# Performance work log

Hardware: AMD Instinct MI355X
Metric: run time of the kernel (lower is better)

The kernel has to match this reference:

```python
"""Hybrid bidirectional encoder layer applied to two request groups with shared weights.
Per layer: RMSNorm -> one combined input projection whose columns are split between two parallel
head groups (A: chunked spatial-gating MLP, B: mixture of dilated sliding-window attentions with ALiBi,
combined by softmax denominators) -> per-group RMSNorm -> concat -> one output projection -> residual;
RMSNorm -> 4-head cross-attention into 256 memory tokens -> residual;
RMSNorm -> gated MLP with centred depthwise conv (width 3) -> residual. Final RMSNorm.
Inputs: x_prompt (BATCH,SEQ,D_MODEL), x_sample (DEC_BATCH,DEC_SEQ,D_MODEL),
mem_prompt (BATCH,N_MEM,D_MODEL), mem_sample (DEC_BATCH,N_MEM,D_MODEL), per-layer weights stacked on a leading DEPTH axis.
Outputs: (y_prompt (BATCH,SEQ,D_MODEL), y_sample (DEC_BATCH,DEC_SEQ,D_MODEL)).
"""
import jax, jax.numpy as jnp
from jax import lax


D_MODEL = 4096
BATCH = 1
SEQ = 16384
DEPTH = 1
DEC_BATCH = 8
DEC_SEQ = 2048

HEAD_DIM = 128
A_HEADS = 16
A_WIDTH = A_HEADS * HEAD_DIM
CHUNK = 128
B_HEADS = 16
B_WIDTH = B_HEADS * HEAD_DIM
DILATION_PATTERNS = ((128, 1), (512, 4), (2048, 16))
MIX_WIDTH = A_WIDTH + B_WIDTH
IN_WIDTH = 2 * A_WIDTH + 3 * B_WIDTH
N_MEM = 256
X_HEADS = 4
X_WIDTH = X_HEADS * HEAD_DIM
D_FF = 11008
CONV_WIDTH = 3
EPS = 1e-6
NEG = -1e30


def rmsnorm(x, g):
    xf = x.astype(jnp.float32)
    y = xf * lax.rsqrt(jnp.mean(xf * xf, axis=-1, keepdims=True) + EPS)
    return (y * g.astype(jnp.float32)).astype(x.dtype)


def layernorm(x, g, b):
    xf = x.astype(jnp.float32)
    mu = jnp.mean(xf, axis=-1, keepdims=True)
    var = jnp.mean(jnp.square(xf - mu), axis=-1, keepdims=True)
    y = (xf - mu) * lax.rsqrt(var + EPS)
    return (y * g.astype(jnp.float32) + b.astype(jnp.float32)).astype(x.dtype)


def alibi_slopes(n_heads):
    return jnp.exp2(-8.0 * jnp.arange(1, n_heads + 1, dtype=jnp.float32) / n_heads)


def spatial_gating(z, ln_g, ln_b, w_s, b_s):
    u, v = jnp.split(z, 2, axis=-1)
    v = layernorm(v, ln_g, ln_b)
    B, S, _ = v.shape
    v = v.reshape(B, S // CHUNK, CHUNK, A_HEADS, HEAD_DIM)
    mixed = jnp.einsum('gts,bcsge->bctge', w_s, v) + b_s.T[None, None, :, :, None]
    return u * mixed.reshape(B, S, A_WIDTH)


def dilated_window_attention(q, k, v, slopes, window, dilation):
    B, S, H, E = q.shape
    half = (window // 2) // dilation
    blk = half
    unit = dilation * blk
    Sp = -(-S // unit) * unit
    nb = Sp // unit
    pad = ((0, 0), (0, Sp - S), (0, 0), (0, 0))

    def to_blocks(a):
        return jnp.pad(a, pad).reshape(B, nb, blk, dilation, H, E)

    def with_neighbours(a):
        ap = jnp.pad(a, ((0, 0), (1, 1)) + ((0, 0),) * (a.ndim - 2))
        return jnp.concatenate([ap[:, :-2], ap[:, 1:-1], ap[:, 2:]], axis=2)

    qb = to_blocks(q).astype(jnp.float32)
    kb = with_neighbours(to_blocks(k)).astype(jnp.float32)
    vb = with_neighbours(to_blocks(v)).astype(jnp.float32)
    valid = (jnp.arange(Sp) < S).reshape(1, nb, blk, dilation)
    kvalid = with_neighbours(valid)

    s = jnp.einsum('bnirhe,bnjrhe->bnrhij', qb, kb) * (HEAD_DIM ** -0.5)
    dist = jnp.abs(jnp.arange(3 * blk)[None, :] - blk - jnp.arange(blk)[:, None])
    bias = -slopes[:, None, None] * (dist * dilation).astype(jnp.float32)
    mask = (dist <= half)[None, None, None, None] & kvalid.transpose(0, 1, 3, 2)[:, :, :, None, None, :]
    s = jnp.where(mask, s + bias, NEG)
    m = jnp.max(s, axis=-1, keepdims=True)
    p = jnp.exp(s - m)
    den = jnp.sum(p, axis=-1, keepdims=True)
    o = jnp.einsum('bnrhij,bnjrhe->bnirhe', p / den, vb)
    lse = (m + jnp.log(den))[..., 0]
    o = o.reshape(B, Sp, H, E)[:, :S]
    lse = lse.transpose(0, 1, 4, 2, 3).reshape(B, Sp, H)[:, :S]
    return o, lse


def dilated_attention_mixture(q, k, v):
    slopes = alibi_slopes(B_HEADS)
    outs, lses = [], []
    for window, dilation in DILATION_PATTERNS:
        o, lse = dilated_window_attention(q, k, v, slopes, window, dilation)
        outs.append(o)
        lses.append(lse)
    w = jax.nn.softmax(jnp.stack(lses, axis=0), axis=0)
    o = jnp.einsum('pbsh,pbshe->bshe', w, jnp.stack(outs, axis=0))
    return o.astype(q.dtype)


def memory_cross_attention(h, mem, mem_g, w_xq, w_xkv, w_xo):
    B, S, _ = h.shape
    q = (h @ w_xq).reshape(B, S, X_HEADS, HEAD_DIM)
    kv = (rmsnorm(mem, mem_g) @ w_xkv).reshape(B, mem.shape[1], 2, X_HEADS, HEAD_DIM)
    k, v = kv[:, :, 0], kv[:, :, 1]
    s = jnp.einsum('bshe,bnhe->bhsn', q.astype(jnp.float32), k.astype(jnp.float32)) * (HEAD_DIM ** -0.5)
    p = jax.nn.softmax(s, axis=-1)
    o = jnp.einsum('bhsn,bnhe->bshe', p, v.astype(jnp.float32)).astype(h.dtype)
    return o.reshape(B, S, X_WIDTH) @ w_xo


def conv_gated_ffn(h, w_up, conv_w, conv_b, w_down):
    S = h.shape[1]
    z = h @ w_up
    r = CONV_WIDTH // 2
    zp = jnp.pad(z, ((0, 0), (r, r), (0, 0)))
    z = sum(zp[:, i:i + S] * conv_w[i] for i in range(CONV_WIDTH)) + conv_b
    gate, val = jnp.split(z, 2, axis=-1)
    return (jax.nn.silu(gate) * val) @ w_down


def encoder_layer(x, mem, norm_mix_g, w_in, sg_ln_g, sg_ln_b, sg_w, sg_b, grp_a_g, grp_b_g, w_out,
                  norm_x_g, mem_norm_g, w_xq, w_xkv, w_xo, norm_ffn_g, w_up, conv_w, conv_b, w_down):
    B, S, _ = x.shape
    h = rmsnorm(x, norm_mix_g)
    proj = h @ w_in
    za = proj[..., :2 * A_WIDTH]
    qkv = proj[..., 2 * A_WIDTH:].reshape(B, S, 3, B_HEADS, HEAD_DIM)
    a_out = spatial_gating(jax.nn.gelu(za), sg_ln_g, sg_ln_b, sg_w, sg_b)
    b_out = dilated_attention_mixture(qkv[:, :, 0], qkv[:, :, 1], qkv[:, :, 2]).reshape(B, S, B_WIDTH)
    mixed = jnp.concatenate([rmsnorm(a_out, grp_a_g), rmsnorm(b_out, grp_b_g)], axis=-1)
    x = x + mixed @ w_out
    x = x + memory_cross_attention(rmsnorm(x, norm_x_g), mem, mem_norm_g, w_xq, w_xkv, w_xo)
    x = x + conv_gated_ffn(rmsnorm(x, norm_ffn_g), w_up, conv_w, conv_b, w_down)
    return x


def setup_inputs(seed: int = 0) -> dict:
    key = jax.random.key(seed)
    ks = jax.random.split(key, 24)
    f32 = jnp.float32

    def nrm(k, shape, scale):
        return jax.random.normal(k, shape, f32) * scale

    def gain(k, shape):
        return 1.0 + 0.01 * jax.random.normal(k, shape, f32)

    L = DEPTH
    return {
        'x_prompt': nrm(ks[0], (BATCH, SEQ, D_MODEL), 1.0),
        'x_sample': nrm(ks[1], (DEC_BATCH, DEC_SEQ, D_MODEL), 1.0),
        'mem_prompt': nrm(ks[2], (BATCH, N_MEM, D_MODEL), 1.0),
        'mem_sample': nrm(ks[3], (DEC_BATCH, N_MEM, D_MODEL), 1.0),
        'norm_mix_g': gain(ks[4], (L, D_MODEL)),
        'w_in': nrm(ks[5], (L, D_MODEL, IN_WIDTH), D_MODEL ** -0.5),
        'sg_ln_g': gain(ks[6], (L, A_WIDTH)),
        'sg_ln_b': nrm(ks[7], (L, A_WIDTH), 0.01),
        'sg_w': nrm(ks[8], (L, A_HEADS, CHUNK, CHUNK), CHUNK ** -0.5),
        'sg_b': gain(ks[9], (L, A_HEADS, CHUNK)),
        'grp_a_g': gain(ks[10], (L, A_WIDTH)),
        'grp_b_g': gain(ks[11], (L, B_WIDTH)),
        'w_out': nrm(ks[12], (L, MIX_WIDTH, D_MODEL), MIX_WIDTH ** -0.5),
        'norm_x_g': gain(ks[13], (L, D_MODEL)),
        'mem_norm_g': gain(ks[14], (L, D_MODEL)),
        'w_xq': nrm(ks[15], (L, D_MODEL, X_WIDTH), D_MODEL ** -0.5),
        'w_xkv': nrm(ks[16], (L, D_MODEL, 2 * X_WIDTH), D_MODEL ** -0.5),
        'w_xo': nrm(ks[17], (L, X_WIDTH, D_MODEL), X_WIDTH ** -0.5),
        'norm_ffn_g': gain(ks[18], (L, D_MODEL)),
        'w_up': nrm(ks[19], (L, D_MODEL, 2 * D_FF), D_MODEL ** -0.5),
        'conv_w': nrm(ks[20], (L, CONV_WIDTH, 2 * D_FF), CONV_WIDTH ** -0.5),
        'conv_b': nrm(ks[21], (L, 2 * D_FF), 0.01),
        'w_down': nrm(ks[22], (L, D_FF, D_MODEL), D_FF ** -0.5),
        'final_g': gain(ks[23], (D_MODEL,)),
    }


def reference(x_prompt, x_sample, mem_prompt, mem_sample, norm_mix_g, w_in, sg_ln_g, sg_ln_b, sg_w, sg_b,
              grp_a_g, grp_b_g, w_out, norm_x_g, mem_norm_g, w_xq, w_xkv, w_xo, norm_ffn_g, w_up,
              conv_w, conv_b, w_down, final_g):
    layer_params = (norm_mix_g, w_in, sg_ln_g, sg_ln_b, sg_w, sg_b, grp_a_g, grp_b_g, w_out,
                    norm_x_g, mem_norm_g, w_xq, w_xkv, w_xo, norm_ffn_g, w_up, conv_w, conv_b, w_down)

    def run(x, mem):
        for l in range(DEPTH):
            x = encoder_layer(x, mem, *[p[l] for p in layer_params])
        return rmsnorm(x, final_g)

    y_prompt = run(x_prompt, mem_prompt)
    y_sample = run(x_sample, mem_sample)
    return (y_prompt, y_sample)
```

## Files before the change

### kernel.hip

```cpp
#include <hip/hip_runtime.h>
#include <cstdio>
#include <cstdint>
namespace pg8 {
#define PG8_LAS __attribute__((address_space(3)))
typedef unsigned short bf16_t;
typedef short bf16x8 __attribute__((ext_vector_type(8)));
typedef float f32x4 __attribute__((ext_vector_type(4)));
typedef unsigned u32x4 __attribute__((ext_vector_type(4)));
constexpr int BM = 256, BK = 64, HALF = 128, HTB = HALF * BK * 2  , STAGE_BYTES = 8 * HTB, NXCD = 8, WGM = 8;

__host__ __device__ __forceinline__ int lds_byte(int r, int c) { const int st = (r >> 4) * 2 + (c >> 5), rr = r & 15, cc = c & 31, ob = rr * 64 + cc * 2; return st * 1024 + (ob ^ (((ob >> 9) & 1) << 5)); }
__host__ __device__ __forceinline__ void stage_rc(int b, int& R, int& C) { const int st = b / 1024, sb = b % 1024, swz = sb ^ (((sb >> 9) & 1) << 5); R = (st >> 1) * 16 + swz / 64; C = (st & 1) * 32 + (swz % 64) / 2; }
__host__ __device__ __forceinline__ int perm32(int rho) { const int n = rho >> 4, i = rho & 15; return 8 * (i >> 2) + 4 * n + (i & 3); }

struct Unit { int pm, pn; };
struct Gemm { const bf16_t* A; const bf16_t* Bt; int M, N, K; };

struct StaticOrder {
    int nM, nN, nwg, G, c;
    __host__ __device__ void init(int M, int N, int G_, int c_) { nM = M / BM; nN = N / BM; nwg = nM * nN; G = G_; c = c_; }
    __host__ __device__ bool next(int i, Unit& u) const {
        const long L = (long)i * G + c; if (L >= nwg) return false;
        int wgid = (int)L; { const int q = nwg / NXCD, r = nwg % NXCD, xcd = wgid % NXCD, off = wgid / NXCD; wgid = (xcd < r ? xcd * (q + 1) : r * (q + 1) + (xcd - r) * q) + off; }
        const int nig = WGM * nN, gid = wgid / nig, fm = gid * WGM, gsz = (nM - fm) < WGM ? (nM - fm) : WGM;
// ... 2 lines not shown
    __device__ __forceinline__ void a_ready(const Unit&) const {}
    __device__ __forceinline__ void done(const Unit&) const {}
};

typedef float f32x2 __attribute__((ext_vector_type(2)));
typedef __bf16 bf16x2v __attribute__((ext_vector_type(2)));
__device__ __forceinline__ unsigned cvt_pk_bf16(float lo, float hi) { const f32x2 v = {lo, hi}; return __builtin_bit_cast(unsigned, __builtin_convertvector(v, bf16x2v)); }
__device__ __forceinline__ float gelu_tanh(float x) {
    const float t = x * (1.0f + 0.044715f * x * x) * (-2.3022082f);
    return x * __builtin_amdgcn_rcpf(1.0f + __builtin_amdgcn_exp2f(t));
}
struct EpiInProj {
    static constexpr bool PERM = true, AFTER_DRAIN = false;
    bf16_t* O; int ldc; float qscale;
    __device__ __forceinline__ void operator()(const f32x4 (&acc)[2][2][4][2], const Unit& u, int wr, int wc, int fr, int fq) const {
        const int row0 = u.pm * BM + wr * 64 + fr, col0 = u.pn * BM + wc * 32 + 8 * fq;
        const bool do_gelu = u.pn < 16; const float sc = (u.pn >= 16 && u.pn < 24) ? qscale : 1.0f;
#pragma unroll
        for (int ai = 0; ai < 2; ++ai)
#pragma unroll
            for (int m = 0; m < 4; ++m) { bf16_t* rowp = O + (size_t)(row0 + ai * HALF + m * 16) * ldc + col0;
#pragma unroll
                for (int bj = 0; bj < 2; ++bj) { f32x4 v0 = acc[ai][bj][m][0], v1 = acc[ai][bj][m][1];
                    if (do_gelu) {
#pragma unroll
                        for (int j = 0; j < 4; ++j) { v0[j] = gelu_tanh(v0[j]); v1[j] = gelu_tanh(v1[j]); } }
                    else { v0 = v0 * sc; v1 = v1 * sc; }
                    u32x4 w; w.x = cvt_pk_bf16(v0[0], v0[1]); w.y = cvt_pk_bf16(v0[2], v0[3]); w.z = cvt_pk_bf16(v1[0], v1[1]); w.w = cvt_pk_bf16(v1[2], v1[3]);
                    *(u32x4*)(rowp + bj * HALF) = w; } }
    }
};
struct EpiBf16S {
    static constexpr bool PERM = true, AFTER_DRAIN = false;
    bf16_t* O; int ldc; float scale;
    __device__ __forceinline__ void operator()(const f32x4 (&acc)[2][2][4][2], const Unit& u, int wr, int wc, int fr, int fq) const {
        const int row0 = u.pm * BM + wr * 64 + fr, col0 = u.pn * BM + wc * 32 + 8 * fq;
#pragma unroll
        for (int ai = 0; ai < 2; ++ai)
#pragma unroll
            for (int m = 0; m < 4; ++m) { bf16_t* rowp = O + (size_t)(row0 + ai * HALF + m * 16) * ldc + col0;
#pragma unroll
                for (int bj = 0; bj < 2; ++bj) { const f32x4 v0 = acc[ai][bj][m][0] * scale, v1 = acc[ai][bj][m][1] * scale;
                    u32x4 w; w.x = cvt_pk_bf16(v0[0], v0[1]); w.y = cvt_pk_bf16(v0[2], v0[3]); w.z = cvt_pk_bf16(v1[0], v1[1]); w.w = cvt_pk_bf16(v1[2], v1[3]);
                    *(u32x4*)(rowp + bj * HALF) = w; } }
    }
};
struct EpiResF32 {
    static constexpr bool PERM = false, AFTER_DRAIN = false;
    const float* base0; const float* base1; int split_pm; float* out; int ldc;
    __device__ __forceinline__ void operator()(const f32x4 (&acc)[2][2][4][2], const Unit& u, int wr, int wc, int fr, int fq) const {
        const int rowl = wr * 64 + fr, col0 = u.pn * BM + wc * 32 + 4 * fq;
        const float* bp = (u.pm < split_pm) ? base0 + (size_t)u.pm * BM * ldc : base1 + (size_t)(u.pm - split_pm) * BM * ldc;
        float* op = out + (size_t)u.pm * BM * ldc;
#pragma unroll
        for (int ai = 0; ai < 2; ++ai)
#pragma unroll
            for (int m = 0; m < 4; ++m) { const size_t off = (size_t)(rowl + ai * HALF + m * 16) * ldc + col0;
#pragma unroll
                for (int bj = 0; bj < 2; ++bj)
#pragma unroll
                    for (int n = 0; n < 2; ++n) { const f32x4 b = *(const f32x4*)(bp + off + bj * HALF + n * 16); *(f32x4*)(op + off + bj * HALF + n * 16) = b + acc[ai][bj][m][n]; } }
    }
};

template <class Epi, class Sched, bool ALIGN_EPI = false, bool SP2 = false>
__device__ __forceinline__ void gemm_phase(PG8_LAS unsigned char* lds, const Gemm g, const Sched& S, const Epi& E) {
    const int tid = threadIdx.x, wid = __builtin_amdgcn_readfirstlane(tid >> 6), lane = tid & 63, wr = wid >> 2, wc = wid & 3, fr = lane & 15, fq = lane >> 4;
    const int K = g.K, nt = K / BK;
    unsigned voffA[2], voffB[2];
#pragma unroll
    for (int i = 0; i < 2; ++i) { int R, C; stage_rc(tid * 16 + i * 8192, R, C); const int Rb = Epi::PERM ? ((R & ~31) + perm32(R & 31)) : R;
        voffA[i] = (unsigned)(R * K + C) * 2u; voffB[i] = (unsigned)(Rb * K + C) * 2u; }
    const size_t kstep = (size_t)(BK * 2);
    const size_t hstep = (size_t)HALF * K * 2;
    const size_t tstep = 2 * hstep;
    const unsigned ldsw = (unsigned)wid * 1024u;
    const int aoff = lds_byte(wr * 64 + fr, fq * 8), boff = lds_byte(wc * 32 + fr, fq * 8);
#define PG8_SA(b, h) (((b) * 2 + (h)) * HTB)
#define PG8_SB(b, h) ((4 + (b) * 2 + (h)) * HTB)
#define PG8_STAGE(bufoff, gbase, voff) do { _Pragma("unroll") for (int _i = 0; _i < 2; ++_i) \
        __builtin_amdgcn_global_load_lds((const unsigned*)((const char*)(gbase) + (voff)[_i]), (PG8_LAS unsigned*)(lds + (bufoff) + ldsw + _i * 8192), 16, 0, 0); } while (0)
#define PG8_LDA(dst, b, h) do { _Pragma("unroll") for (int m = 0; m < 4; ++m) _Pragma("unroll") for (int k = 0; k < 2; ++k) dst[m][k] = *(const PG8_LAS bf16x8*)(lds + PG8_SA(b, h) + aoff + m * 2048 + k * 1024); } while (0)
#define PG8_LDB(dst, b, h) do { _Pragma("unroll") for (int n = 0; n < 2; ++n) _Pragma("unroll") for (int k = 0; k < 2; ++k) dst[n][k] = *(const PG8_LAS bf16x8*)(lds + PG8_SB(b, h) + boff + n * 2048 + k * 1024); } while (0)
#define PG8_MMA(ai, bj, At, Bt) do { __builtin_amdgcn_s_setprio(1); _Pragma("unroll") for (int m = 0; m < 4; ++m) _Pragma("unroll") for (int n = 0; n < 2; ++n) _Pragma("unroll") for (int k = 0; k < 2; ++k) \
        acc[ai][bj][m][n] = __builtin_amdgcn_mfma_f32_16x16x32_bf16(Bt[n][k], At[m][k], acc[ai][bj][m][n], 0, 0, 0); __builtin_amdgcn_s_setprio(0); } while (0)
#define PG8_WAIT_V(n) asm volatile("s_waitcnt vmcnt(" #n ")" ::: "memory")
#define PG8_WAIT_L(n) asm volatile("s_waitcnt lgkmcnt(" #n ")" ::: "memory")
#define PG8_BAR __builtin_amdgcn_s_barrier()
#define PG8_SCHED __builtin_amdgcn_sched_barrier(0)
    Unit cur, nxt; int ui = 0;
    if (!S.next(0, cur)) return;
    f32x4 acc[2][2][4][2];
#pragma unroll
    for (int a = 0; a < 2; ++a)
#pragma unroll
        for (int b = 0; b < 2; ++b)
#pragma unroll
            for (int m = 0; m < 4; ++m)
#pragma unroll
                for (int n = 0; n < 2; ++n) acc[a][b][m][n] = (f32x4){0.f, 0.f, 0.f, 0.f};
// ... 68 lines not shown
    if constexpr (!ALIGN_EPI) { if (wr == 0) PG8_BAR; }
    PG8_BAR;
    if constexpr (Epi::AFTER_DRAIN) { E.fused(acc, cur, wr, wc, fr, fq, lds, wid, lane); S.done(cur); }
#undef PG8_SA
#undef PG8_SB
#undef PG8_STAGE
#undef PG8_LDA
#undef PG8_LDB
#undef PG8_MMA
#undef PG8_WAIT_V
#undef PG8_WAIT_L
#undef PG8_BAR
#undef PG8_SCHED
}
}

constexpr int NWAVES = 8;
constexpr int DM = 4096, MTOK = 32768, MPROMPT = 16384, SEQ_S = 2048;
constexpr int HD = 128, NHEAD = 16, AWID = 2048, BWID = 2048, INW = 10240, NMEMROWS = 2304, XW = 512, XHEADS = 4, DFF = 11008;
constexpr int QOFF = 4096, KOFF = 6144, VOFF = 8192;
constexpr float EPS = 1e-6f;
constexpr float LOG2E = 1.4426950408889634f;
constexpr float QSCALE = 0.08838834764831845f * LOG2E;

constexpr size_t MiB = 1u << 20;
constexpr size_t WS_CTL = 0, CTL_ZERO_BYTES = 1 * MiB;
constexpr size_t WS_SGW = 1 * MiB;
constexpr size_t WS_WIN = 2 * MiB, WS_WOUT = 82 * MiB, WS_WXQ = 114 * MiB, WS_WXKV = 118 * MiB, WS_WXO = 126 * MiB, WS_WUP = 130 * MiB, WS_WDN = 302 * MiB;
constexpr size_t WS_HN = 388 * MiB;
constexpr size_t WS_PROJ = 644 * MiB;
constexpr size_t WS_MEMN = 1284 * MiB;
constexpr size_t WS_KVX = 1302 * MiB;
constexpr size_t WS_END = 1307 * MiB;
constexpr size_t PJ_QX = 0, PJ_OX = 32 * MiB;
constexpr size_t PJ_Z = 0, PJ_G = 368 * MiB;
constexpr size_t OUT_OP = 0, OP_STRIDE = 128 * MiB, OUT_LSE = 384 * MiB;
constexpr int CW_BAR = 4096;

constexpr int RING_OFF = 0, RING_BYTES = 131072;
constexpr int LDSCTL_OFF = RING_BYTES, MISC_OFF = LDSCTL_OFF + 320;
constexpr int LDS_BYTES = 147456;
constexpr int IMG_PITCH = 320;

#define GAS __attribute__((address_space(1)))
#define LAS __attribute__((address_space(3)))
typedef unsigned short bf16;
typedef unsigned v4u __attribute__((ext_vector_type(4)));
typedef unsigned v2u __attribute__((ext_vector_type(2)));
typedef float f32x4 __attribute__((ext_vector_type(4)));
typedef float f32x16 __attribute__((ext_vector_type(16)));
typedef short bf16x8 __attribute__((ext_vector_type(8)));
typedef short s16x4 __attribute__((ext_vector_type(4)));
typedef GAS unsigned gu32;
#define RLX_AGENT __ATOMIC_RELAXED, __HIP_MEMORY_SCOPE_AGENT
#define LDS_WAIT() asm volatile("s_waitcnt lgkmcnt(0)" ::: "memory")
#define VM_WAIT() asm volatile("s_waitcnt vmcnt(0)" ::: "memory")
#define SBAR() __builtin_amdgcn_sched_barrier(0)
__device__ __forceinline__ unsigned pk2(float lo, float hi) { return pg8::cvt_pk_bf16(lo, hi); }
__device__ __forceinline__ float bflo(unsigned w) { return __uint_as_float(w << 16); }
__device__ __forceinline__ float bfhi(unsigned w) { return __uint_as_float(w & 0xffff0000u); }

#define XB_TMO      128
#define XB_XCNT(j)  (256  + 64 * (j))
#define XB_XSUB(j)  (1280 + 64 * (j))
#define XB_XGEN(j)  (2304 + 64 * (j))
#define XB_TOP      3328
#define XB_TOPGEN   3392
#define XCD_BAR_WORDS 3456
#define XB_SPIN_CAP (1u << 23)

// ... 149 lines not shown
#pragma unroll
        for (int d = 0; d < 4; ++d) o[d] = __builtin_amdgcn_mfma_f32_32x32x16_bf16(PK8(a[d][0], a[d][1]), s2 ? pb1 : pb0, o[d], 0, 0, 0);
    }
}

__device__ __forceinline__ void attn_store(const f32x16 (&o)[4], float l, bf16* orow, int hi) {
    const float inv = 1.0f / l;
#pragma unroll
    for (int d = 0; d < 4; ++d)
#pragma unroll
        for (int g4 = 0; g4 < 4; ++g4) { v2u w; w.x = pk2(o[d][4 * g4] * inv, o[d][4 * g4 + 1] * inv); w.y = pk2(o[d][4 * g4 + 2] * inv, o[d][4 * g4 + 3] * inv);
            *(GAS v2u*)(orow + 32 * d + 8 * g4 + 4 * hi) = w; }
}

struct Args { const float* in[24]; float* out; unsigned char* ws; int ph_lo, ph_hi; };
enum { I_XP = 0, I_XS, I_MEMP, I_MEMS, I_NMIXG, I_WIN, I_SGLNG, I_SGLNB, I_SGW, I_SGB, I_GAG, I_GBG, I_WOUT, I_NXG, I_MEMG, I_WXQ, I_WXKV, I_WXO, I_NFFNG, I_WUP, I_CONVW, I_CONVB, I_WDN, I_FING };

__global__ void __launch_bounds__(NWAVES * 64, 2) fwd_kernel(Args args) {
    extern __shared__ __attribute__((aligned(16))) unsigned char lds_raw[];
    LAS unsigned char* lds = (LAS unsigned char*)lds_raw;
    volatile LAS unsigned* MISC = (volatile LAS unsigned*)(lds + MISC_OFF);
    const int tid = threadIdx.x, lane = tid & 63, wave = __builtin_amdgcn_readfirstlane(tid >> 6);
    const int G = gridDim.x, gw = blockIdx.x * NWAVES + wave, NGW = G * NWAVES;
    unsigned char* ws = args.ws;
    gu32* ctl = (gu32*)(ws + WS_CTL);
    bf16* SGWB = (bf16*)(ws + WS_SGW);
    bf16* Win_t = (bf16*)(ws + WS_WIN); bf16* Wout_t = (bf16*)(ws + WS_WOUT); bf16* Wxq_t = (bf16*)(ws + WS_WXQ); bf16* Wxkv_t = (bf16*)(ws + WS_WXKV);
    bf16* Wxo_t = (bf16*)(ws + WS_WXO); bf16* Wup_t = (bf16*)(ws + WS_WUP); bf16* Wdn_t = (bf16*)(ws + WS_WDN);
    bf16* HN = (bf16*)(ws + WS_HN); bf16* PROJ = (bf16*)(ws + WS_PROJ); bf16* MEMN = (bf16*)(ws + WS_MEMN); bf16* KVX = (bf16*)(ws + WS_KVX);
    bf16* QX = (bf16*)(ws + WS_PROJ + PJ_QX); bf16* OX = (bf16*)(ws + WS_PROJ + PJ_OX); bf16* ZB = (bf16*)(ws + WS_PROJ + PJ_Z); bf16* GB = (bf16*)(ws + WS_PROJ + PJ_G);
    float* OUT = args.out;
    unsigned char* outb = (unsigned char*)args.out;
    float* LSE = (float*)(outb + OUT_LSE);

    for (int u = tid; u < (LDS_BYTES - LDSCTL_OFF) / 4; u += NWAVES * 64) ((LAS unsigned*)(lds + LDSCTL_OFF))[u] = 0u;
    __syncthreads();
    XcdBarrier bar = xcd_barrier_post((unsigned*)(ctl + CW_BAR), MISC + 8);
#define GRID_BAR() xcd_barrier(bar)
    const int lo = args.ph_lo, hi_ph = args.ph_hi;
#ifdef PHMASK
#define IN(k) ((PHMASK >> (k)) & 1)
#else
#define IN(k) (lo <= (k) && (k) < hi_ph)
#endif

    if (IN(0)) {
        LAS float* scr = (LAS float*)(lds + RING_OFF + wave * 16384);
        constexpr int I_1 = (DM / 64) * (INW / 32), I_2 = (DM / 64) * (DM / 32), I_3 = (DM / 64) * (XW / 32), I_4 = (DM / 64) * (2 * XW / 32), I_5 = (XW / 64) * (DM / 32),
                      I_6 = (DM / 64) * (2 * DFF / 32), I_7 = (DFF / 64) * (DM / 32);
        constexpr int NITEMS = I_1 + I_2 + I_3 + I_4 + I_5 + I_6 + I_7;
        for (int it = gw; it < NITEMS; it += NGW) {
            int r = it;
            if (r < I_1) { p0_transpose_item(args.in[I_WIN], DM, INW, Win_t, scr, r, lane); continue; } r -= I_1;
            if (r < I_2) { p0_transpose_item(args.in[I_WOUT], DM, DM, Wout_t, scr, r, lane); continue; } r -= I_2;
            if (r < I_3) { p0_transpose_item(args.in[I_WXQ], DM, XW, Wxq_t, scr, r, lane); continue; } r -= I_3;
            if (r < I_4) { p0_transpose_item(args.in[I_WXKV], DM, 2 * XW, Wxkv_t, scr, r, lane); continue; } r -= I_4;
            if (r < I_5) { p0_transpose_item(args.in[I_WXO], XW, DM, Wxo_t, scr, r, lane); continue; } r -= I_5;
            if (r < I_6) { p0_transpose_item(args.in[I_WUP], DM, 2 * DFF, Wup_t, scr, r, lane); continue; } r -= I_6;
            p0_transpose_item(args.in[I_WDN], DFF, DM, Wdn_t, scr, r, lane);
        }
        for (int i = blockIdx.x * 512 + tid; i < NHEAD * 128 * 128 / 2; i += G * 512) { const float2 v = ((const float2*)args.in[I_SGW])[i]; ((unsigned*)SGWB)[i] = pk2(v.x, v.y); }
        for (int mrow = gw; mrow < MTOK; mrow += NGW) {
            const float* xr = mrow < MPROMPT ? args.in[I_XP] + (size_t)mrow * DM : args.in[I_XS] + (size_t)(mrow - MPROMPT) * DM;
            rms_row_to_bf16(xr, args.in[I_NMIXG], HN + (size_t)mrow * DM, lane); }
        for (int mrow = gw; mrow < NMEMROWS; mrow += NGW) {
            const float* xr = mrow < 256 ? args.in[I_MEMP] + (size_t)mrow * DM : args.in[I_MEMS] + (size_t)(mrow - 256) * DM;
            rms_row_to_bf16(xr, args.in[I_MEMG], MEMN + (size_t)mrow * DM, lane); }
        GRID_BAR();
    }

    if (IN(1)) {
        { pg8::Gemm g{HN, Win_t, MTOK, INW, DM}; pg8::StaticOrder S; S.init(MTOK, INW, G, (int)blockIdx.x);
          pg8::EpiInProj E{PROJ, INW, QSCALE};
          pg8::gemm_phase<pg8::EpiInProj, pg8::StaticOrder, true, true>(lds + RING_OFF, g, S, E); }
        { pg8::Gemm g{MEMN, Wxkv_t, NMEMROWS, 2 * XW, DM}; pg8::StaticOrder S; S.init(NMEMROWS, 2 * XW, G, (int)blockIdx.x);
          pg8::EpiBf16S E{KVX, 2 * XW, 1.0f};
          pg8::gemm_phase<pg8::EpiBf16S, pg8::StaticOrder, true, true>(lds + RING_OFF, g, S, E); }
        GRID_BAR();
    }

    if (IN(2)) {
#ifndef NO_SG
        LAS float* stat_mean = (LAS float*)(lds + 81920); LAS float* stat_rstd = stat_mean + 128; LAS float* ssqL = stat_mean + 256;
        const float* lng = args.in[I_SGLNG]; const float* lnb = args.in[I_SGLNB]; const float* sgb = args.in[I_SGB]; const float* gag = args.in[I_GAG];
        for (int ck = blockIdx.x; ck < MTOK / 128; ck += G) {
            const int R0 = ck * 128;
            for (int rr = 0; rr < 16; ++rr) { const int srow = wave * 16 + rr; const GAS v4u* vp = (const GAS v4u*)(PROJ + (size_t)(R0 + srow) * INW + AWID) + lane;
                float x[32]; float sm = 0.f;
#pragma unroll
                for (int j = 0; j < 4; ++j) { const v4u w = vp[64 * j];
                    x[8 * j + 0] = bflo(w.x); x[8 * j + 1] = bfhi(w.x); x[8 * j + 2] = bflo(w.y); x[8 * j + 3] = bfhi(w.y); x[8 * j + 4] = bflo(w.z); x[8 * j + 5] = bfhi(w.z); x[8 * j + 6] = bflo(w.w); x[8 * j + 7] = bfhi(w.w); }
#pragma unroll
                for (int j = 0; j < 32; ++j) sm += x[j];
                const float mean = wave_sum(sm) * (1.f / AWID); float sq = 0.f;
#pragma unroll
                for (int j = 0; j < 32; ++j) { const float d = x[j] - mean; sq += d * d; }
                const float rstd = 1.0f / sqrtf(wave_sum(sq) * (1.f / AWID) + EPS);
                if (lane == 0) { stat_mean[srow] = mean; stat_rstd[srow] = rstd; } }
            __syncthreads();
            const int hh = wave >> 2, tb = wave & 3, c = lane & 31, hi = lane >> 5;
            float ssq = 0.f;
            for (int hp = 0; hp < 8; ++hp) {
                { const int ch32 = tid & 31, colbase = 256 * hp + 8 * ch32;
                  float gv[8], bv[8];
#pragma unroll
                  for (int j = 0; j < 8; ++j) { gv[j] = lng[colbase + j]; bv[j] = lnb[colbase + j]; }
                  LAS unsigned char* ib = lds + (ch32 >> 4) * (128 * IMG_PITCH) + 16 * (ch32 & 15);
#pragma unroll
                  for (int i = 0; i < 8; ++i) { const int srow = (tid >> 5) + 16 * i;
                      const v4u w = *(const GAS v4u*)(PROJ + (size_t)(R0 + srow) * INW + AWID + colbase);
                      const float mu = stat_mean[srow], rs = stat_rstd[srow];
                      v4u o;
                      o.x = pk2((bflo(w.x) - mu) * rs * gv[0] + bv[0], (bfhi(w.x) - mu) * rs * gv[1] + bv[1]);
                      o.y = pk2((bflo(w.y) - mu) * rs * gv[2] + bv[2], (bfhi(w.y) - mu) * rs * gv[3] + bv[3]);
                      o.z = pk2((bflo(w.z) - mu) * rs * gv[4] + bv[4], (bfhi(w.z) - mu) * rs * gv[5] + bv[5]);
                      o.w = pk2((bflo(w.w) - mu) * rs * gv[6] + bv[6], (bfhi(w.w) - mu) * rs * gv[7] + bv[7]);
                      *(LAS v4u*)(ib + srow * IMG_PITCH) = o; } }
                __syncthreads();
                { int lz = lane; asm volatile("" : "+v"(lz)); const int c = lz & 31, hi = lz >> 5;
// ... 10 lines not shown
                  const unsigned rb = (unsigned)(uintptr_t)(lds + hh * (128 * IMG_PITCH)) + (unsigned)((8 * hi + ((lz & 15) >> 2)) * IMG_PITCH + 32 * ((lz >> 4) & 1) + 8 * (lz & 3));
#pragma unroll
                  for (int ks = 0; ks < 8; ++ks) {
                      s16x4 a[4][2];
#pragma unroll
                      for (int d = 0; d < 4; ++d)
#pragma unroll
                          for (int tt = 0; tt < 2; ++tt) a[d][tt] = tr_read(rb + (unsigned)((16 * ks + 4 * tt) * IMG_PITCH + 64 * d));
                      LDS_WAIT(); SBAR();
#pragma unroll
                      for (int d = 0; d < 4; ++d) acc[d] = __builtin_amdgcn_mfma_f32_32x32x16_bf16(PK8(a[d][0], a[d][1]), wf[ks], acc[d], 0, 0, 0);
                  }
                  const float bs = sgb[g * 128 + t];
                  const bf16* urow = PROJ + (size_t)(R0 + t) * INW + g * 128 + 4 * hi;
                  bf16* orow = HN + (size_t)(R0 + t) * DM + g * 128 + 4 * hi;
#pragma unroll
                  for (int d = 0; d < 4; ++d)
#pragma unroll
                      for (int g4 = 0; g4 < 4; ++g4) { const v2u uu = *(const GAS v2u*)(urow + 32 * d + 8 * g4);
                          const float a0 = bflo(uu.x) * (acc[d][4 * g4] + bs), a1 = bfhi(uu.x) * (acc[d][4 * g4 + 1] + bs), a2 = bflo(uu.y) * (acc[d][4 * g4 + 2] + bs), a3 = bfhi(uu.y) * (acc[d][4 * g4 + 3] + bs);
                          ssq += (a0 * a0 + a1 * a1) + (a2 * a2 + a3 * a3);
                          v2u w; w.x = pk2(a0, a1); w.y = pk2(a2, a3); *(GAS v2u*)(orow + 32 * d + 8 * g4) = w; }
                }
                __syncthreads();
            }
            ssq = half_swap_sum(ssq);
            if (hi == 0) ssqL[hh * 128 + 32 * tb + c] = ssq;
            VM_WAIT();
            __syncthreads();
            { const int cc = tid & 255;
              float gg[8];
#pragma unroll
              for (int j = 0; j < 8; ++j) gg[j] = gag[8 * cc + j];
              for (int i = 0; i < 64; ++i) { const int t = (tid >> 8) + 2 * i; const float rs = 1.0f / sqrtf((ssqL[t] + ssqL[128 + t]) * (1.f / AWID) + EPS);
                  GAS v4u* p = (GAS v4u*)(HN + (size_t)(R0 + t) * DM + 8 * cc); const v4u w = *p; v4u o;
                  o.x = pk2(bflo(w.x) * rs * gg[0], bfhi(w.x) * rs * gg[1]); o.y = pk2(bflo(w.y) * rs * gg[2], bfhi(w.y) * rs * gg[3]);
                  o.z = pk2(bflo(w.z) * rs * gg[4], bfhi(w.z) * rs * gg[5]); o.w = pk2(bflo(w.w) * rs * gg[6], bfhi(w.w) * rs * gg[7]); *p = o; } }
            __syncthreads();
        }
#endif
#ifndef NO_DIL
        { LAS unsigned char* img = lds + wave * (32 * IMG_PITCH);
          const int c = lane & 31, hi = lane >> 5;
          constexpr int NITEM = 3 * NHEAD * (MTOK / 32);
          const int ipw = (NITEM + NGW - 1) / NGW; const int it0 = gw * ipw, it1 = (it0 + ipw < NITEM) ? it0 + ipw : NITEM;
          for (int it = it0; it < it1; ++it) {
              const int p = it / (NHEAD * 1024), rem = it % (NHEAD * 1024), h = rem / 1024, tbk = rem % 1024;
              const int d = (p == 0) ? 1 : (p == 1 ? 4 : 16);
              int base, S, local;
              if (tbk < 512) { base = 0; S = MPROMPT; local = tbk; } else { base = MPROMPT + SEQ_S * ((tbk - 512) >> 6); S = SEQ_S; local = (tbk - 512) & 63; }
              const int nq = S / d, bpr = nq / 32, r = local / bpr, qb = local % bpr;
              const float slope2d = __builtin_amdgcn_exp2f(-0.5f * (float)(h + 1)) * LOG2E * (float)d;
              const size_t rowq = (size_t)(base + (32 * qb + c) * d + r);
              bf16x8 qf[8];
              { const bf16* qp = PROJ + rowq * INW + QOFF + h * HD + 8 * hi;
#pragma unroll
                for (int ks = 0; ks < 8; ++ks) qf[ks] = *(const GAS bf16x8*)(qp + 16 * ks); }
              f32x16 o[4];
#pragma unroll
              for (int dd = 0; dd < 4; ++dd)
#pragma unroll
                  for (int i = 0; i < 16; ++i) o[dd][i] = 0.f;
              float m = -1e30f, l = 0.f;
              const size_t vstride4 = (size_t)4 * d * INW;
#pragma unroll 1
              for (int j = 0; j < 5; ++j) { const int kt = (j & 1) ? -((j + 1) >> 1) : (j >> 1);
// ... 12 lines not shown
        const float* gbg = args.in[I_GBG];
        for (int row = gw; row < MTOK; row += NGW) {
            const int h = lane >> 2;
            const float l0 = LSE[((size_t)0 * MTOK + row) * NHEAD + h], l1 = LSE[((size_t)1 * MTOK + row) * NHEAD + h], l2 = LSE[((size_t)2 * MTOK + row) * NHEAD + h];
            const float mx = fmaxf(l0, fmaxf(l1, l2));
            float w0 = __builtin_amdgcn_exp2f(l0 - mx), w1 = __builtin_amdgcn_exp2f(l1 - mx), w2 = __builtin_amdgcn_exp2f(l2 - mx);
            const float inv = 1.0f / (w0 + w1 + w2); w0 *= inv; w1 *= inv; w2 *= inv;
            float b[32];
#pragma unroll
            for (int j = 0; j < 32; ++j) b[j] = 0.f;
#pragma unroll
            for (int p = 0; p < 3; ++p) { const float wp = p == 0 ? w0 : (p == 1 ? w1 : w2);
                const GAS v4u* op = (const GAS v4u*)((const bf16*)(outb + OUT_OP + (size_t)p * OP_STRIDE) + (size_t)row * BWID + 32 * lane);
#pragma unroll
                for (int j = 0; j < 4; ++j) { const v4u w = op[j];
                    b[8 * j + 0] += wp * bflo(w.x); b[8 * j + 1] += wp * bfhi(w.x); b[8 * j + 2] += wp * bflo(w.y); b[8 * j + 3] += wp * bfhi(w.y);
                    b[8 * j + 4] += wp * bflo(w.z); b[8 * j + 5] += wp * bfhi(w.z); b[8 * j + 6] += wp * bflo(w.w); b[8 * j + 7] += wp * bfhi(w.w); } }
            float sq = 0.f;
#pragma unroll
            for (int j = 0; j < 32; ++j) sq += b[j] * b[j];
            const float rs = 1.0f / sqrtf(wave_sum(sq) * (1.f / BWID) + EPS);
            GAS v4u* dst = (GAS v4u*)(HN + (size_t)row * DM + AWID + 32 * lane);
            const GAS f32x4* gp = (const GAS f32x4*)(gbg + 32 * lane);
#pragma unroll
            for (int j = 0; j < 4; ++j) { const f32x4 ga = gp[2 * j], gc = gp[2 * j + 1]; v4u o;
                o.x = pk2(b[8 * j + 0] * rs * ga.x, b[8 * j + 1] * rs * ga.y); o.y = pk2(b[8 * j + 2] * rs * ga.z, b[8 * j + 3] * rs * ga.w);
                o.z = pk2(b[8 * j + 4] * rs * gc.x, b[8 * j + 5] * rs * gc.y); o.w = pk2(b[8 * j + 6] * rs * gc.z, b[8 * j + 7] * rs * gc.w); dst[j] = o; }
        }
        GRID_BAR();
    }

    if (IN(4)) {
        pg8::Gemm g{HN, Wout_t, MTOK, DM, DM}; pg8::StaticOrder S; S.init(MTOK, DM, G, (int)blockIdx.x);
        pg8::EpiResF32 E{args.in[I_XP], args.in[I_XS], MPROMPT / 256, OUT, DM};
        pg8::gemm_phase<pg8::EpiResF32, pg8::StaticOrder, true, true>(lds + RING_OFF, g, S, E);
        GRID_BAR();
    }
    if (IN(5)) {
        for (int mrow = gw; mrow < MTOK; mrow += NGW) rms_row_to_bf16(OUT + (size_t)mrow * DM, args.in[I_NXG], HN + (size_t)mrow * DM, lane);
        GRID_BAR();
    }
    if (IN(6)) {
        pg8::Gemm g{HN, Wxq_t, MTOK, XW, DM}; pg8::StaticOrder S; S.init(MTOK, XW, G, (int)blockIdx.x);
        pg8::EpiBf16S E{QX, XW, QSCALE};
        pg8::gemm_phase<pg8::EpiBf16S, pg8::StaticOrder, true, true>(lds + RING_OFF, g, S, E);
        GRID_BAR();
    }
    if (IN(7)) {
        LAS unsigned char* img = lds + wave * (32 * IMG_PITCH);
        const int c = lane & 31, hi = lane >> 5;
        constexpr int NITEM = XHEADS * (MTOK / 32);
        const int ipw = (NITEM + NGW - 1) / NGW; const int it0 = gw * ipw, it1 = (it0 + ipw < NITEM) ? it0 + ipw : NITEM;
        for (int it = it0; it < it1; ++it) {
            const int xh = it / 1024, tbk = it % 1024, R = 32 * tbk;
            const int mrow0 = (R < MPROMPT) ? 0 : 256 + 256 * ((R - MPROMPT) / SEQ_S);
            bf16x8 qf[8];
            { const bf16* qp = QX + (size_t)(R + c) * XW + xh * HD + 8 * hi;
#pragma unroll
              for (int ks = 0; ks < 8; ++ks) qf[ks] = *(const GAS bf16x8*)(qp + 16 * ks); }
            f32x16 o[4];
#pragma unroll
            for (int dd = 0; dd < 4; ++dd)
#pragma unroll
                for (int i = 0; i < 16; ++i) o[dd][i] = 0.f;
            float m = -1e30f, l = 0.f;
            for (int kt = 0; kt < 8; ++kt) {
                const bf16* kp = KVX + (size_t)(mrow0 + 32 * kt + c) * (2 * XW) + xh * HD + 8 * hi;
                const bf16* vp = KVX + (size_t)(mrow0 + 32 * kt + (lane >> 4)) * (2 * XW) + XW + xh * HD + 8 * (lane & 15);
                attn_tile<false>(o, m, l, qf, kp, vp, (size_t)4 * 2 * XW, img, 0.f, lane, 0);
            }
            attn_store(o, l, OX + (size_t)(R + c) * XW + xh * HD, hi);
        }
        GRID_BAR();
    }
    if (IN(8)) {
        pg8::Gemm g{OX, Wxo_t, MTOK, DM, XW}; pg8::StaticOrder S; S.init(MTOK, DM, G, (int)blockIdx.x);
        pg8::EpiResF32 E{OUT, OUT, 1 << 30, OUT, DM};
        pg8::gemm_phase<pg8::EpiResF32, pg8::StaticOrder, true, true>(lds + RING_OFF, g, S, E);
        GRID_BAR();
    }
    if (IN(9)) {
        for (int mrow = gw; mrow < MTOK; mrow += NGW) rms_row_to_bf16(OUT + (size_t)mrow * DM, args.in[I_NFFNG], HN + (size_t)mrow * DM, lane);
        GRID_BAR();
    }
    if (IN(10)) {
        const float* cw = args.in[I_CONVW]; const float* cb = args.in[I_CONVB];
#pragma unroll
        for (int ch = 0; ch < 4; ++ch) {
            const int p_lo = 32 * ch - (ch == 1 ? 1 : 0), np = 32 + (ch < 2 ? 1 : 0), zrow0 = p_lo * 256, r0 = 8192 * ch;
            { pg8::Gemm g{HN + (size_t)zrow0 * DM, Wup_t, np * 256, 2 * DFF, DM}; pg8::StaticOrder S; S.init(np * 256, 2 * DFF, G, (int)blockIdx.x);
              pg8::EpiBf16S E{ZB, 2 * DFF, 1.0f};
              pg8::gemm_phase<pg8::EpiBf16S, pg8::StaticOrder, true, true>(lds + RING_OFF, g, S, E); }
            GRID_BAR();
            { constexpr int NCC = DFF / 8, NRB = 8192 / 16;
              for (int item = blockIdx.x * 512 + tid; item < NCC * NRB; item += G * 512) {
                  const int cc = item % NCC, rb = item / NCC, col = 8 * cc, t0 = r0 + 16 * rb;
                  float wg[3][8], wv[3][8], bg[8], bvv[8];
#pragma unroll
                  for (int k = 0; k < 3; ++k)
#pragma unroll
                      for (int j = 0; j < 8; ++j) { wg[k][j] = cw[k * (2 * DFF) + col + j]; wv[k][j] = cw[k * (2 * DFF) + DFF + col + j]; }
#pragma unroll
                  for (int j = 0; j < 8; ++j) { bg[j] = cb[col + j]; bvv[j] = cb[DFF + col + j]; }
                  const bf16* zbase = ZB + (size_t)(t0 - zrow0) * (2 * DFF) + col;
                  v4u gp, gc, gn, vp, vc, vn;
                  const bool first_has_prev = (t0 < MPROMPT) ? (t0 != 0) : ((t0 & (SEQ_S - 1)) != 0);
                  if (first_has_prev) { gp = *(const GAS v4u*)(zbase - (size_t)(2 * DFF)); vp = *(const GAS v4u*)(zbase - (size_t)(2 * DFF) + DFF); } else { gp = (v4u){0u, 0u, 0u, 0u}; vp = gp; }
                  gc = *(const GAS v4u*)(zbase); vc = *(const GAS v4u*)(zbase + DFF);
                  for (int rr = 0; rr < 16; ++rr) { const int t = t0 + rr;
                      const bool has_next = (t < MPROMPT) ? (t != MPROMPT - 1) : ((t & (SEQ_S - 1)) != SEQ_S - 1);
                      if (has_next) { gn = *(const GAS v4u*)(zbase + (size_t)(rr + 1) * (2 * DFF)); vn = *(const GAS v4u*)(zbase + (size_t)(rr + 1) * (2 * DFF) + DFF); } else { gn = (v4u){0u, 0u, 0u, 0u}; vn = gn; }
                      float og[8];
#define CG(j, P, C, N, VP, VC, VN, SEL) { const float zg = SEL(P) * wg[0][j] + SEL(C) * wg[1][j] + SEL(N) * wg[2][j] + bg[j]; const float zv = SEL(VP) * wv[0][j] + SEL(VC) * wv[1][j] + SEL(VN) * wv[2][j] + bvv[j]; \
                          og[j] = zg * __builtin_amdgcn_rcpf(1.0f + __builtin_amdgcn_exp2f(-LOG2E * zg)) * zv; }
                      CG(0, gp.x, gc.x, gn.x, vp.x, vc.x, vn.x, bflo) CG(1, gp.x, gc.x, gn.x, vp.x, vc.x, vn.x, bfhi)
                      CG(2, gp.y, gc.y, gn.y, vp.y, vc.y, vn.y, bflo) CG(3, gp.y, gc.y, gn.y, vp.y, vc.y, vn.y, bfhi)
                      CG(4, gp.z, gc.z, gn.z, vp.z, vc.z, vn.z, bflo) CG(5, gp.z, gc.z, gn.z, vp.z, vc.z, vn.z, bfhi)
                      CG(6, gp.w, gc.w, gn.w, vp.w, vc.w, vn.w, bflo) CG(7, gp.w, gc.w, gn.w, vp.w, vc.w, vn.w, bfhi)
#undef CG
                      v4u o; o.x = pk2(og[0], og[1]); o.y = pk2(og[2], og[3]); o.z = pk2(og[4], og[5]); o.w = pk2(og[6], og[7]);
                      *(GAS v4u*)(GB + (size_t)(t - r0) * DFF + col) = o;
                      gp = gc; gc = gn; vp = vc; vc = vn; }
              } }
            GRID_BAR();
            { pg8::Gemm g{GB, Wdn_t, 8192, DM, DFF}; pg8::StaticOrder S; S.init(8192, DM, G, (int)blockIdx.x);
              float* ob = OUT + (size_t)r0 * DM;
              pg8::EpiResF32 E{ob, ob, 1 << 30, ob, DM};
              pg8::gemm_phase<pg8::EpiResF32, pg8::StaticOrder, true, true>(lds + RING_OFF, g, S, E); }
            GRID_BAR();
        }
    }
    if (IN(11)) {
        for (int mrow = gw; mrow < MTOK; mrow += NGW) rms_row_inplace(OUT + (size_t)mrow * DM, args.in[I_FING], lane);
    }
#undef IN
#undef GRID_BAR
}

extern "C" void kernel_launch(void* const* d_in, const int* in_sizes, int n_in, void* d_out, int out_size, void* d_ws, size_t ws_size, hipStream_t stream) {
    static int grid = 0;
    if (grid == 0) {
        if (n_in != 24 || out_size != MTOK * DM || ws_size < WS_END) { fprintf(stderr, "kernel_launch: unexpected shapes (n_in %d, out %d, ws %zu)\n", n_in, out_size, ws_size); grid = -1; return; }
        int dev = 0, cus = 0, per_cu = 0;
        if (hipGetDevice(&dev) != hipSuccess || hipDeviceGetAttribute(&cus, hipDeviceAttributeMultiprocessorCount, dev) != hipSuccess) { grid = -1; return; }
        if (hipFuncSetAttribute((const void*)fwd_kernel, hipFuncAttributeMaxDynamicSharedMemorySize, LDS_BYTES) != hipSuccess) { fprintf(stderr, "kernel_launch: hipFuncSetAttribute failed\n"); grid = -1; return; }
        if (hipOccupancyMaxActiveBlocksPerMultiprocessor(&per_cu, (const void*)fwd_kernel, NWAVES * 64, LDS_BYTES) != hipSuccess || per_cu < 1) { fprintf(stderr, "kernel_launch: occupancy query reports %d\n", per_cu); }
        (void)hipGetLastError();
        grid = cus;
    }
    if (grid < 0) return;
    if (hipMemsetAsync((char*)d_ws + WS_CTL, 0, CTL_ZERO_BYTES, stream) != hipSuccess) { fprintf(stderr, "kernel_launch: memset failed\n"); return; }
    Args a{};
    for (int i = 0; i < 24; ++i) a.in[i] = (const float*)d_in[i];
    a.out = (float*)d_out; a.ws = (unsigned char*)d_ws; a.ph_lo = 0; a.ph_hi = 12;
    hipLaunchKernelGGL(fwd_kernel, dim3(grid), dim3(NWAVES * 64), LDS_BYTES, stream, a);
    const hipError_t le = hipPeekAtLastError();
    if (le != hipSuccess) fprintf(stderr, "kernel_launch: launch failed: %s\n", hipGetErrorName(le));
}
```

Before: 13.26 ms.

## Fuse RMSNorm statistics into residual GEMM epilogues and defer row scaling

```diff
diff --git a/kernel.hip b/kernel.hip
--- a/kernel.hip
+++ b/kernel.hip
@@ -58,13 +58,14 @@
 };
 struct EpiBf16S {
     static constexpr bool PERM = true, AFTER_DRAIN = false;
-    bf16_t* O; int ldc; float scale;
+    bf16_t* O; int ldc; float scale0; const float* ssq;
     __device__ __forceinline__ void operator()(const f32x4 (&acc)[2][2][4][2], const Unit& u, int wr, int wc, int fr, int fq) const {
         const int row0 = u.pm * BM + wr * 64 + fr, col0 = u.pn * BM + wc * 32 + 8 * fq;
 #pragma unroll
         for (int ai = 0; ai < 2; ++ai)
 #pragma unroll
             for (int m = 0; m < 4; ++m) { bf16_t* rowp = O + (size_t)(row0 + ai * HALF + m * 16) * ldc + col0;
+                const float scale = ssq ? scale0 * __builtin_amdgcn_rsqf(ssq[row0 + ai * HALF + m * 16] * (1.0f / 4096.0f) + 1e-6f) : scale0;
 #pragma unroll
                 for (int bj = 0; bj < 2; ++bj) { const f32x4 v0 = acc[ai][bj][m][0] * scale, v1 = acc[ai][bj][m][1] * scale;
                     u32x4 w; w.x = cvt_pk_bf16(v0[0], v0[1]); w.y = cvt_pk_bf16(v0[2], v0[3]); w.z = cvt_pk_bf16(v1[0], v1[1]); w.w = cvt_pk_bf16(v1[2], v1[3]);
@@ -89,9 +90,41 @@
     }
 };
 
+struct EpiResNorm {
+    static constexpr bool PERM = true, AFTER_DRAIN = false;
+    const float* base0; const float* base1; int split_pm; float* out; int ldc; bf16_t* hn; const float* g; float* ssq;
+    __device__ __forceinline__ void operator()(const f32x4 (&acc)[2][2][4][2], const Unit& u, int wr, int wc, int fr_, int fq_) const {
+        int fr = fr_, fq = fq_; asm volatile("" : "+v"(fr), "+v"(fq));
+        const int rowl = wr * 64 + fr, col0 = u.pn * BM + wc * 32 + 8 * fq;
+        const float* bp = (u.pm < split_pm) ? base0 + (size_t)u.pm * BM * ldc : base1 + (size_t)(u.pm - split_pm) * BM * ldc;
+        float* op = out + (size_t)u.pm * BM * ldc;
+        f32x4 gv[2][2];
+#pragma unroll
+        for (int bj = 0; bj < 2; ++bj)
+#pragma unroll
+            for (int n = 0; n < 2; ++n) gv[bj][n] = hn ? *(const f32x4*)(g + col0 + bj * HALF + 4 * n) : (f32x4){0.f, 0.f, 0.f, 0.f};
+#pragma unroll
+        for (int ai = 0; ai < 2; ++ai)
+#pragma unroll
+            for (int m = 0; m < 4; ++m) { const int r = rowl + ai * HALF + m * 16; const size_t off = (size_t)r * ldc + col0; float sq = 0.f;
+#pragma unroll
+                for (int bj = 0; bj < 2; ++bj) {
+                    const f32x4 x0 = *(const f32x4*)(bp + off + bj * HALF) + acc[ai][bj][m][0], x1 = *(const f32x4*)(bp + off + bj * HALF + 4) + acc[ai][bj][m][1];
+                    *(f32x4*)(op + off + bj * HALF) = x0; *(f32x4*)(op + off + bj * HALF + 4) = x1;
+                    sq += (x0[0] * x0[0] + x0[1] * x0[1]) + (x0[2] * x0[2] + x0[3] * x0[3]) + (x1[0] * x1[0] + x1[1] * x1[1]) + (x1[2] * x1[2] + x1[3] * x1[3]);
+                    if (hn) { const f32x4 h0 = x0 * gv[bj][0], h1 = x1 * gv[bj][1];
+                        u32x4 w; w.x = cvt_pk_bf16(h0[0], h0[1]); w.y = cvt_pk_bf16(h0[2], h0[3]); w.z = cvt_pk_bf16(h1[0], h1[1]); w.w = cvt_pk_bf16(h1[2], h1[3]);
+                        *(u32x4*)(hn + (size_t)u.pm * BM * ldc + off + bj * HALF) = w; } }
+                sq += __shfl_xor(sq, 16); sq += __shfl_xor(sq, 32);
+                if (fq == 0) __hip_atomic_fetch_add(ssq + (size_t)u.pm * BM + r, sq, __ATOMIC_RELAXED, __HIP_MEMORY_SCOPE_AGENT);
+                asm volatile("" ::: "memory"); }
+    }
+};
+
 template <class Epi, class Sched, bool ALIGN_EPI = false, bool SP2 = false>
 __device__ __forceinline__ void gemm_phase(PG8_LAS unsigned char* lds, const Gemm g, const Sched& S, const Epi& E) {
-    const int tid = threadIdx.x, wid = __builtin_amdgcn_readfirstlane(tid >> 6), lane = tid & 63, wr = wid >> 2, wc = wid & 3, fr = lane & 15, fq = lane >> 4;
+    int tid_ = threadIdx.x; asm volatile("" : "+v"(tid_));
+    const int tid = tid_, wid = __builtin_amdgcn_readfirstlane(tid >> 6), lane = tid & 63, wr = wid >> 2, wc = wid & 3, fr = lane & 15, fq = lane >> 4;
     const int K = g.K, nt = K / BK;
     unsigned voffA[2], voffB[2];
 #pragma unroll
@@ -226,10 +259,12 @@
 constexpr size_t WS_MEMN = 1284 * MiB;
 constexpr size_t WS_KVX = 1302 * MiB;
 constexpr size_t WS_END = 1307 * MiB;
-constexpr size_t PJ_QX = 0, PJ_OX = 32 * MiB;
+constexpr size_t PJ_QX = 0, PJ_OX = 32 * MiB, PJ_H2 = 64 * MiB;
 constexpr size_t PJ_Z = 0, PJ_G = 368 * MiB;
 constexpr size_t OUT_OP = 0, OP_STRIDE = 128 * MiB, OUT_LSE = 384 * MiB;
 constexpr int CW_BAR = 4096;
+constexpr int CW_SSQ1 = 16384, CW_SSQ2 = CW_SSQ1 + MTOK, CW_SSQ3 = CW_SSQ2 + MTOK;
+static_assert((CW_SSQ3 + MTOK) * 4 <= (int)CTL_ZERO_BYTES, "CTL words inside the memset region");
 
 constexpr int RING_OFF = 0, RING_BYTES = 131072;
 constexpr int LDSCTL_OFF = RING_BYTES, MISC_OFF = LDSCTL_OFF + 320;
@@ -445,6 +480,8 @@
     float* OUT = args.out;
     unsigned char* outb = (unsigned char*)args.out;
     float* LSE = (float*)(outb + OUT_LSE);
+    bf16* H2 = (bf16*)(ws + WS_PROJ + PJ_H2);
+    float* SSQ1 = (float*)(ws + WS_CTL) + CW_SSQ1; float* SSQ2 = (float*)(ws + WS_CTL) + CW_SSQ2; float* SSQ3 = (float*)(ws + WS_CTL) + CW_SSQ3;
 
     for (int u = tid; u < (LDS_BYTES - LDSCTL_OFF) / 4; u += NWAVES * 64) ((LAS unsigned*)(lds + LDSCTL_OFF))[u] = 0u;
     __syncthreads();
@@ -487,7 +524,7 @@
           pg8::EpiInProj E{PROJ, INW, QSCALE};
           pg8::gemm_phase<pg8::EpiInProj, pg8::StaticOrder, true, true>(lds + RING_OFF, g, S, E); }
         { pg8::Gemm g{MEMN, Wxkv_t, NMEMROWS, 2 * XW, DM}; pg8::StaticOrder S; S.init(NMEMROWS, 2 * XW, G, (int)blockIdx.x);
-          pg8::EpiBf16S E{KVX, 2 * XW, 1.0f};
+          pg8::EpiBf16S E{KVX, 2 * XW, 1.0f, nullptr};
           pg8::gemm_phase<pg8::EpiBf16S, pg8::StaticOrder, true, true>(lds + RING_OFF, g, S, E); }
         GRID_BAR();
     }
@@ -498,6 +535,7 @@
         const float* lng = args.in[I_SGLNG]; const float* lnb = args.in[I_SGLNB]; const float* sgb = args.in[I_SGB]; const float* gag = args.in[I_GAG];
         for (int ck = blockIdx.x; ck < MTOK / 128; ck += G) {
             const int R0 = ck * 128;
+#pragma unroll 4
             for (int rr = 0; rr < 16; ++rr) { const int srow = wave * 16 + rr; const GAS v4u* vp = (const GAS v4u*)(PROJ + (size_t)(R0 + srow) * INW + AWID) + lane;
                 float x[32]; float sm = 0.f;
 #pragma unroll
@@ -574,6 +612,7 @@
               float gg[8];
 #pragma unroll
               for (int j = 0; j < 8; ++j) gg[j] = gag[8 * cc + j];
+#pragma unroll 8
               for (int i = 0; i < 64; ++i) { const int t = (tid >> 8) + 2 * i; const float rs = 1.0f / sqrtf((ssqL[t] + ssqL[128 + t]) * (1.f / AWID) + EPS);
                   GAS v4u* p = (GAS v4u*)(HN + (size_t)(R0 + t) * DM + 8 * cc); const v4u w = *p; v4u o;
                   o.x = pk2(bflo(w.x) * rs * gg[0], bfhi(w.x) * rs * gg[1]); o.y = pk2(bflo(w.y) * rs * gg[2], bfhi(w.y) * rs * gg[3]);
@@ -652,17 +691,13 @@
 
     if (IN(4)) {
         pg8::Gemm g{HN, Wout_t, MTOK, DM, DM}; pg8::StaticOrder S; S.init(MTOK, DM, G, (int)blockIdx.x);
-        pg8::EpiResF32 E{args.in[I_XP], args.in[I_XS], MPROMPT / 256, OUT, DM};
-        pg8::gemm_phase<pg8::EpiResF32, pg8::StaticOrder, true, true>(lds + RING_OFF, g, S, E);
+        pg8::EpiResNorm E{args.in[I_XP], args.in[I_XS], MPROMPT / 256, OUT, DM, H2, args.in[I_NXG], SSQ1};
+        pg8::gemm_phase<pg8::EpiResNorm, pg8::StaticOrder, true, true>(lds + RING_OFF, g, S, E);
         GRID_BAR();
     }
-    if (IN(5)) {
-        for (int mrow = gw; mrow < MTOK; mrow += NGW) rms_row_to_bf16(OUT + (size_t)mrow * DM, args.in[I_NXG], HN + (size_t)mrow * DM, lane);
-        GRID_BAR();
-    }
     if (IN(6)) {
-        pg8::Gemm g{HN, Wxq_t, MTOK, XW, DM}; pg8::StaticOrder S; S.init(MTOK, XW, G, (int)blockIdx.x);
-        pg8::EpiBf16S E{QX, XW, QSCALE};
+        pg8::Gemm g{H2, Wxq_t, MTOK, XW, DM}; pg8::StaticOrder S; S.init(MTOK, XW, G, (int)blockIdx.x);
+        pg8::EpiBf16S E{QX, XW, QSCALE, SSQ1};
         pg8::gemm_phase<pg8::EpiBf16S, pg8::StaticOrder, true, true>(lds + RING_OFF, g, S, E);
         GRID_BAR();
     }
@@ -695,12 +730,8 @@
     }
     if (IN(8)) {
         pg8::Gemm g{OX, Wxo_t, MTOK, DM, XW}; pg8::StaticOrder S; S.init(MTOK, DM, G, (int)blockIdx.x);
-        pg8::EpiResF32 E{OUT, OUT, 1 << 30, OUT, DM};
-        pg8::gemm_phase<pg8::EpiResF32, pg8::StaticOrder, true, true>(lds + RING_OFF, g, S, E);
-        GRID_BAR();
-    }
-    if (IN(9)) {
-        for (int mrow = gw; mrow < MTOK; mrow += NGW) rms_row_to_bf16(OUT + (size_t)mrow * DM, args.in[I_NFFNG], HN + (size_t)mrow * DM, lane);
+        pg8::EpiResNorm E{OUT, OUT, 1 << 30, OUT, DM, HN, args.in[I_NFFNG], SSQ2};
+        pg8::gemm_phase<pg8::EpiResNorm, pg8::StaticOrder, true, true>(lds + RING_OFF, g, S, E);
         GRID_BAR();
     }
     if (IN(10)) {
@@ -709,7 +740,7 @@
         for (int ch = 0; ch < 4; ++ch) {
             const int p_lo = 32 * ch - (ch == 1 ? 1 : 0), np = 32 + (ch < 2 ? 1 : 0), zrow0 = p_lo * 256, r0 = 8192 * ch;
             { pg8::Gemm g{HN + (size_t)zrow0 * DM, Wup_t, np * 256, 2 * DFF, DM}; pg8::StaticOrder S; S.init(np * 256, 2 * DFF, G, (int)blockIdx.x);
-              pg8::EpiBf16S E{ZB, 2 * DFF, 1.0f};
+              pg8::EpiBf16S E{ZB, 2 * DFF, 1.0f, SSQ2 + zrow0};
               pg8::gemm_phase<pg8::EpiBf16S, pg8::StaticOrder, true, true>(lds + RING_OFF, g, S, E); }
             GRID_BAR();
             { constexpr int NCC = DFF / 8, NRB = 8192 / 16;
@@ -745,13 +776,21 @@
             GRID_BAR();
             { pg8::Gemm g{GB, Wdn_t, 8192, DM, DFF}; pg8::StaticOrder S; S.init(8192, DM, G, (int)blockIdx.x);
               float* ob = OUT + (size_t)r0 * DM;
-              pg8::EpiResF32 E{ob, ob, 1 << 30, ob, DM};
-              pg8::gemm_phase<pg8::EpiResF32, pg8::StaticOrder, true, true>(lds + RING_OFF, g, S, E); }
+              pg8::EpiResNorm E{ob, ob, 1 << 30, ob, DM, nullptr, nullptr, SSQ3 + r0};
+              pg8::gemm_phase<pg8::EpiResNorm, pg8::StaticOrder, true, true>(lds + RING_OFF, g, S, E); }
             GRID_BAR();
         }
     }
     if (IN(11)) {
-        for (int mrow = gw; mrow < MTOK; mrow += NGW) rms_row_inplace(OUT + (size_t)mrow * DM, args.in[I_FING], lane);
+        const GAS f32x4* gp = (const GAS f32x4*)args.in[I_FING]; GAS f32x4* op = (GAS f32x4*)OUT;
+        const int nth = G * 512;
+        for (int i0 = blockIdx.x * 512 + tid; i0 < MTOK * (DM / 4); i0 += 4 * nth) {
+            f32x4 v[4];
+#pragma unroll
+            for (int k = 0; k < 4; ++k) v[k] = op[i0 + k * nth];
+#pragma unroll
+            for (int k = 0; k < 4; ++k) { const int i = i0 + k * nth; const float rs = __builtin_amdgcn_rsqf(SSQ3[i >> 10] * (1.0f / DM) + EPS); op[i] = v[k] * rs * gp[i & 1023]; }
+        }
     }
 #undef IN
 #undef GRID_BAR
```

Measured after the change: 13.24 ms. No clear change (-0.2%).
